# Kernel tuning notes

Measured on AMD Instinct MI355X. Metric: run time of the kernel, lower is better.

The kernel has to match this reference:

```python
"""One layer of a bidirectional hybrid encoder (Hymba-style parallel head groups), applied to two request batches with the same weights.

Layer:
  x = x + 1/2 * SwiGLU_1(RMSNorm(x))
  h = RMSNorm(x); [hgrn cols | attn cols] = h @ w_in
  x = x + concat(HGRN2_bidir(hgrn cols), WindowGQA(attn cols)) @ w_out
  x = x + 1/2 * SwiGLU_2(RMSNorm(x))

Inputs: x_prompt (BATCH, SEQ, D_MODEL), x_sample (DEC_BATCH, DEC_SEQ, D_MODEL), stacked per-layer weights.
Outputs: (y_prompt (BATCH, SEQ, D_MODEL), y_sample (DEC_BATCH, DEC_SEQ, D_MODEL)).
"""
import math
import jax, jax.numpy as jnp
from jax import lax
import numpy as np

D_MODEL = 1024
BATCH = 2
SEQ = 8192
DEPTH = 1
DEC_BATCH = 8
DEC_SEQ = 8192

MIX_WIDTH = D_MODEL
HG_WIDTH = MIX_WIDTH // 2
HG_EXPAND = 128
HG_HEADS = HG_WIDTH // HG_EXPAND
HG_DV = HG_WIDTH // HG_HEADS
HG_CHUNK = 64
AT_WIDTH = MIX_WIDTH - HG_WIDTH
AT_HEAD_DIM = 64
AT_HEADS = AT_WIDTH // AT_HEAD_DIM
AT_KV_HEADS = 2
WINDOW = 128
BLOCK = 128
ROPE_THETA = 10000.0
D_FF = 2816
EPS = 1e-6
N_IN = 5 * HG_WIDTH + AT_WIDTH + 2 * AT_KV_HEADS * AT_HEAD_DIM


def rmsnorm(x, g):
    xf = x.astype(jnp.float32)
    y = xf * lax.rsqrt(jnp.mean(xf * xf, axis=-1, keepdims=True) + EPS)
    return (y * g.astype(jnp.float32)).astype(x.dtype)


def swiglu(x, wi, wo):
    gu = x @ wi.astype(x.dtype)
    gate, up = jnp.split(gu, 2, axis=-1)
    return (jax.nn.silu(gate) * up) @ wo.astype(x.dtype)


def gla_scan(q, k, v, logf):
    """Chunkwise S_t = diag(f_t) S_{t-1} + k_t^T v_t, o_t = S_t^T q_t.
    q, k, logf: [B,S,H,DK]; v: [B,S,H,DV] (float32). Returns [B,S,H,DV]."""
    B, S, H, DK = q.shape
    DV = v.shape[-1]
    C = HG_CHUNK
    N = S // C

    def to_chunks(a):
        return a.reshape(B, N, C, H, a.shape[-1]).transpose(1, 0, 3, 2, 4)

    qc, kc, vc, fc = to_chunks(q), to_chunks(k), to_chunks(v), to_chunks(logf)
    causal = jnp.tril(jnp.ones((C, C), dtype=bool))[:, :, None]

    def step(state, inp):
        qi, ki, vi, fi = inp
        b = jnp.cumsum(fi, axis=2)
        o_inter = jnp.einsum('bhtk,bhkv->bhtv', qi * jnp.exp(b), state)
        diff = b[:, :, :, None, :] - b[:, :, None, :, :]
        decay = jnp.exp(jnp.where(causal, diff, -jnp.inf))
        A = jnp.einsum('bhtk,bhsk,bhtsk->bhts', qi, ki, decay)
        o_intra = jnp.einsum('bhts,bhsv->bhtv', A, vi)
        b_last = b[:, :, -1:, :]
        new_state = jnp.exp(b_last[:, :, 0, :])[..., None] * state + jnp.einsum(
            'bhsk,bhsv->bhkv', ki * jnp.exp(b_last - b), vi)
        return new_state, o_inter + o_intra

    s0 = jnp.zeros((B, H, DK, DV), jnp.float32)
    _, o = lax.scan(step, s0, (qc, kc, vc, fc))
    return o.transpose(1, 0, 3, 2, 4).reshape(B, S, H, DV)


def hgrn2_bidir(hq, hf_fwd, hf_bwd, hi, hg, lb_fwd, lb_bwd, out_norm):
    """HGRN2 with state expansion, one scan per direction, directions summed. Inputs [B,S,HG_WIDTH]."""
    B, S, _ = hq.shape
    heads = lambda a: a.reshape(B, S, HG_HEADS, -1)
    q = heads(jax.nn.silu(hq.astype(jnp.float32)))
    v = heads(hi.astype(jnp.float32))

    def gates(fpre, lb):
        f = lb + (1.0 - lb) * jax.nn.sigmoid(fpre.astype(jnp.float32))
        return heads(jnp.log(f)), heads(1.0 - f)

    logf_f, k_f = gates(hf_fwd, lb_fwd)
    logf_b, k_b = gates(hf_bwd, lb_bwd)
    o_f = gla_scan(q, k_f, v, logf_f)
    flip = lambda a: jnp.flip(a, axis=1)
    o_b = flip(gla_scan(flip(q), flip(k_b), flip(v), flip(logf_b)))
    o = o_f + o_b
    o = o * lax.rsqrt(jnp.mean(o * o, axis=-1, keepdims=True) + EPS) * out_norm.astype(jnp.float32)
    o = o.reshape(B, S, HG_WIDTH) * jax.nn.silu(hg.astype(jnp.float32))
    return o.astype(hq.dtype)


def rope(x, cos, sin):
    x1, x2 = jnp.split(x, 2, axis=-1)
    return jnp.concatenate([x1 * cos - x2 * sin, x2 * cos + x1 * sin], axis=-1)


def window_gqa(aq, ak, av, q_norm, k_norm, sink):
    """Bidirectional windowed GQA (|t-s| <= WINDOW) with per-head sink logit, banded blocks.
    aq: [B,S,AT_WIDTH]; ak, av: [B,S,AT_KV_HEADS*AT_HEAD_DIM]."""
    B, S, _ = aq.shape
    dt = aq.dtype
    NB = S // BLOCK
    G = AT_HEADS // AT_KV_HEADS
    q = aq.reshape(B, S, AT_HEADS, AT_HEAD_DIM)
    k = ak.reshape(B, S, AT_KV_HEADS, AT_HEAD_DIM)
    v = av.reshape(B, S, AT_KV_HEADS, AT_HEAD_DIM)
    pos = jnp.arange(S, dtype=jnp.float32)
    inv_freq = ROPE_THETA ** (-jnp.arange(0, AT_HEAD_DIM, 2, dtype=jnp.float32) / AT_HEAD_DIM)
    ang = pos[:, None] * inv_freq[None, :]
    cos, sin = jnp.cos(ang)[:, None, :], jnp.sin(ang)[:, None, :]
    q = rope(rmsnorm(q, q_norm).astype(jnp.float32), cos, sin).astype(dt)
    k = rope(rmsnorm(k, k_norm).astype(jnp.float32), cos, sin).astype(dt)

    qb = q.reshape(B, NB, BLOCK, AT_KV_HEADS, G, AT_HEAD_DIM)
    padw = ((0, 0), (BLOCK, BLOCK), (0, 0), (0, 0))

    def band(a):
        ap = jnp.pad(a, padw).reshape(B, NB + 2, BLOCK, AT_KV_HEADS, AT_HEAD_DIM)
        return jnp.concatenate([ap[:, :-2], ap[:, 1:-1], ap[:, 2:]], axis=2)

    kb, vb = band(k), band(v)
    scale = 1.0 / math.sqrt(AT_HEAD_DIM)
    s = jnp.einsum('bnqhgd,bnkhd->bnhgqk', qb, kb, preferred_element_type=jnp.float32) * scale
    kpos = jnp.arange(3 * BLOCK) - BLOCK
    rel = kpos[None, :] - jnp.arange(BLOCK)[:, None]
    abs_k = jnp.arange(NB)[:, None, None] * BLOCK + kpos[None, None, :]
    mask = (jnp.abs(rel) <= WINDOW)[None] & (abs_k >= 0) & (abs_k < S)
    s = jnp.where(mask[None, :, None, None], s, -jnp.inf)
    sink_l = sink.astype(jnp.float32).reshape(AT_KV_HEADS, G)[None, None, :, :, None, None]
    m = jnp.maximum(jnp.max(s, axis=-1, keepdims=True), sink_l)
    p = jnp.exp(s - m)
    p = p / (jnp.sum(p, axis=-1, keepdims=True) + jnp.exp(sink_l - m))
    o = jnp.einsum('bnhgqk,bnkhd->bnqhgd', p.astype(dt), vb)
    return o.reshape(B, S, AT_WIDTH)


def setup_inputs(seed: int = 0) -> dict:
    key = jax.random.key(seed)
    ks = jax.random.split(key, 17)
    nrm = lambda k, shape, s: jax.random.normal(k, shape, jnp.float32) * s
    gain = lambda k, shape: 1.0 + nrm(k, shape, 0.05)
    return {
        "x_prompt": nrm(ks[0], (BATCH, SEQ, D_MODEL), 1.0),
        "x_sample": nrm(ks[1], (DEC_BATCH, DEC_SEQ, D_MODEL), 1.0),
        "ffn1_norm": gain(ks[2], (DEPTH, D_MODEL)),
        "ffn1_wi": nrm(ks[3], (DEPTH, D_MODEL, 2 * D_FF), D_MODEL ** -0.5),
        "ffn1_wo": nrm(ks[4], (DEPTH, D_FF, D_MODEL), D_FF ** -0.5),
        "mix_norm": gain(ks[5], (DEPTH, D_MODEL)),
        "w_in": nrm(ks[6], (DEPTH, D_MODEL, N_IN), D_MODEL ** -0.5),
        "hg_lb_fwd": nrm(ks[7], (DEPTH + 1, HG_WIDTH), 0.5),
        "hg_lb_bwd": nrm(ks[8], (DEPTH + 1, HG_WIDTH), 0.5),
        "hg_out_norm": gain(ks[9], (DEPTH, HG_DV)),
        "q_norm": gain(ks[10], (DEPTH, AT_HEAD_DIM)),
        "k_norm": gain(ks[11], (DEPTH, AT_HEAD_DIM)),
        "attn_sink": nrm(ks[12], (DEPTH, AT_HEADS), 0.5),
        "w_out": nrm(ks[13], (DEPTH, MIX_WIDTH, D_MODEL), MIX_WIDTH ** -0.5),
        "ffn2_norm": gain(ks[14], (DEPTH, D_MODEL)),
        "ffn2_wi": nrm(ks[15], (DEPTH, D_MODEL, 2 * D_FF), D_MODEL ** -0.5),
        "ffn2_wo": nrm(ks[16], (DEPTH, D_FF, D_MODEL), D_FF ** -0.5),
    }


def reference(x_prompt, x_sample, ffn1_norm, ffn1_wi, ffn1_wo, mix_norm, w_in, hg_lb_fwd, hg_lb_bwd,
              hg_out_norm, q_norm, k_norm, attn_sink, w_out, ffn2_norm, ffn2_wi, ffn2_wo):
    lb_f_all = jnp.cumsum(jax.nn.softmax(hg_lb_fwd.astype(jnp.float32), axis=0), axis=0)
    lb_b_all = jnp.cumsum(jax.nn.softmax(hg_lb_bwd.astype(jnp.float32), axis=0), axis=0)
    splits = np.cumsum([HG_WIDTH] * 5 + [AT_WIDTH, AT_KV_HEADS * AT_HEAD_DIM])

    def trunk(x):
        for l in range(DEPTH):
            x = x + 0.5 * swiglu(rmsnorm(x, ffn1_norm[l]), ffn1_wi[l], ffn1_wo[l])
            h = rmsnorm(x, mix_norm[l])
            proj = h @ w_in[l].astype(h.dtype)
            hq, hf_f, hf_b, hi, hg, aq, ak, av = jnp.split(proj, splits, axis=-1)
            o_hg = hgrn2_bidir(hq, hf_f, hf_b, hi, hg, lb_f_all[l], lb_b_all[l], hg_out_norm[l])
            o_at = window_gqa(aq, ak, av, q_norm[l], k_norm[l], attn_sink[l])
            mixed = jnp.concatenate([o_hg, o_at], axis=-1)
            x = x + mixed @ w_out[l].astype(x.dtype)
            x = x + 0.5 * swiglu(rmsnorm(x, ffn2_norm[l]), ffn2_wi[l], ffn2_wo[l])
        return x

    y_prompt = trunk(x_prompt)
    y_sample = trunk(x_sample)
    return (y_prompt, y_sample)
```

## Files before the change

kernel.hip:

```cpp
#include <hip/hip_runtime.h>
#include <hip/hip_cooperative_groups.h>
#include <cstdio>
#include <cmath>
namespace cg = cooperative_groups;
constexpr int DM = 1024, SEQ = 8192, NSEQ = 10, MTOK = NSEQ * SEQ, NPROMPT = 2 * SEQ, DFF = 2816, NIN = 3328;
constexpr float EPSV = 1e-6f;
#include <hip/hip_runtime.h>
#include <cstdio>
#include <cstdint>
namespace pg8 {
#define PG8_LAS __attribute__((address_space(3)))
typedef unsigned short bf16_t;
typedef short bf16x8 __attribute__((ext_vector_type(8)));
typedef float f32x4 __attribute__((ext_vector_type(4)));
typedef unsigned u32x4 __attribute__((ext_vector_type(4)));
constexpr int BM = 256, BK = 64, HALF = 128, HTB = HALF * BK * 2  , STAGE_BYTES = 8 * HTB, NXCD = 8, WGM = 8;

__host__ __device__ __forceinline__ int lds_byte(int r, int c) { const int st = (r >> 4) * 2 + (c >> 5), rr = r & 15, cc = c & 31, ob = rr * 64 + cc * 2; return st * 1024 + (ob ^ (((ob >> 9) & 1) << 5)); }
__host__ __device__ __forceinline__ void stage_rc(int b, int& R, int& C) { const int st = b / 1024, sb = b % 1024, swz = sb ^ (((sb >> 9) & 1) << 5); R = (st >> 1) * 16 + swz / 64; C = (st & 1) * 32 + (swz % 64) / 2; }
__host__ __device__ __forceinline__ int perm32(int rho) { const int n = rho >> 4, i = rho & 15; return 8 * (i >> 2) + 4 * n + (i & 3); }

struct Unit { int pm, pn; };
struct Gemm { const bf16_t* A; const bf16_t* Bt; int M, N, K; };

// ... 233 lines not shown
#pragma unroll
            for (int b = 0; b < 2; ++b)
#pragma unroll
                for (int m = 0; m < 4; ++m)
#pragma unroll
                    for (int n = 0; n < 2; ++n) acc[a][b][m][n] = (f32x4){0.f, 0.f, 0.f, 0.f};
        cur = nxt; cA = nA; cB = nB; ++ui;
        if constexpr (ALIGN_EPI) { if (wr == 1) PG8_BAR; }
    }
    PG8_WAIT_V(0);
    if constexpr (!ALIGN_EPI) { if (wr == 0) PG8_BAR; }
    PG8_BAR;
    if constexpr (Epi::AFTER_DRAIN) { E.fused(acc, cur, wr, wc, fr, fq, lds, wid, lane); S.done(cur); }
#undef PG8_SA
#undef PG8_SB
#undef PG8_STAGE
#undef PG8_LDA
#undef PG8_LDB
#undef PG8_MMA
#undef PG8_WAIT_V
#undef PG8_WAIT_L
#undef PG8_BAR
#undef PG8_SCHED
}
}

#define LAS __attribute__((address_space(3)))
#define DI __device__ __forceinline__
typedef unsigned short bf16;
typedef short bf16x8 __attribute__((ext_vector_type(8)));
typedef float f32x4 __attribute__((ext_vector_type(4)));
typedef float f32x16 __attribute__((ext_vector_type(16)));
typedef unsigned u32x4 __attribute__((ext_vector_type(4)));
typedef unsigned u32x2 __attribute__((ext_vector_type(2)));
#define MFMA32(a, b, c) __builtin_amdgcn_mfma_f32_32x32x16_bf16((a), (b), (c), 0, 0, 0)
#define LDS_WAIT() asm volatile("s_waitcnt lgkmcnt(0)" ::: "memory")

constexpr int NTHREADS = 512, NWAVES = 8;
constexpr int LDS_BYTES = 155648;
constexpr int WQ_OFF = LDS_BYTES - 64;
constexpr int HGW = 512, NATT_UNITS = NSEQ * 2 * (SEQ / 64), NSCAN_UNITS = NSEQ * 16;
constexpr size_t MiB = 1u << 20;
constexpr size_t WS_WI1 = 0, WS_WO1 = 12 * MiB, WS_WIN = 18 * MiB, WS_WOUT = 25 * MiB, WS_WI2 = 27 * MiB, WS_WO2 = 39 * MiB;
constexpr size_t WS_ROPE = 45 * MiB;
constexpr size_t WS_RSTD = 48 * MiB;
constexpr size_t WS_SSQ = 49 * MiB;
constexpr size_t WS_LB = 55 * MiB;
constexpr size_t WS_CNT = 56 * MiB;
constexpr size_t WS_BARW = 57 * MiB;
constexpr size_t WS_XB = 64 * MiB;
constexpr size_t WS_BIG = 224 * MiB;
constexpr size_t WS_O = 744 * MiB;
constexpr size_t WS_VEC = 904 * MiB;
constexpr size_t WS_END = 920 * MiB;
static_assert((size_t)DM * 2 * DFF * 2 <= 12 * MiB && (size_t)DFF * DM * 2 <= 6 * MiB && (size_t)NIN * DM * 2 <= 7 * MiB, "weight map");
static_assert((size_t)MTOK * 16 * 4 <= 6 * MiB && (size_t)MTOK * DM * 2 == 160 * MiB && (size_t)MTOK * NIN * 2 <= 520 * MiB, "ws map");

struct Params {
    const float* xp; const float* xs; const float* ffn1_norm; const float* ffn1_wi; const float* ffn1_wo; const float* mix_norm; const float* w_in;
    const float* lb_fwd; const float* lb_bwd; const float* out_norm; const float* q_norm; const float* k_norm; const float* sink; const float* w_out;
    const float* ffn2_norm; const float* ffn2_wi; const float* ffn2_wo;
    float* out; unsigned char* ws;
    double inv_freq_rev[32];
    int ph_lo, ph_hi, coop, pad;
};

DI float bf2f(unsigned short b) { return __builtin_bit_cast(float, (unsigned)b << 16); }
DI float bflo(unsigned w) { return __builtin_bit_cast(float, w << 16); }
DI float bfhi(unsigned w) { return __builtin_bit_cast(float, w & 0xffff0000u); }
DI unsigned pk2(float lo, float hi) { return pg8::cvt_pk_bf16(lo, hi); }
DI unsigned short f2bf(float f) { unsigned u = __builtin_bit_cast(unsigned, f); u += 0x7fffu + ((u >> 16) & 1u); return (unsigned short)(u >> 16); }
DI float h2f(unsigned short h) { return (float)__builtin_bit_cast(_Float16, h); }
DI int crow(int reg, int h) { return (reg & 3) + 8 * (reg >> 2) + 4 * h; }
DI bf16x8 frag(const LAS unsigned char* base, int ld, int row0, int k0, int lane) { return *(const LAS bf16x8*)(base + ((row0 + (lane & 31)) * ld + k0 + 8 * (lane >> 5)) * 2); }
DI f32x16 zero16() { f32x16 z; for (int i = 0; i < 16; ++i) z[i] = 0.f; return z; }

DI void p0_transpose_item(const float* W, int K, int N, bf16* Wt, const float* gain, int perm, int item, LAS float* scr, int lane) {
    const int ntile = N / 64, nt = item % ntile, kt = item / ntile, k0 = kt * 64, n0 = nt * 64;
    int src = n0 + lane;
    if (perm == 1) { const int pn = n0 >> 8, bj = (n0 >> 7) & 1, i = n0 & 127; src = bj * DFF + pn * 128 + i + lane; }
    if (perm == 2 && n0 >= 2560) {
        const int np = n0 + lane - 2560, t = np >> 8, r = np & 255, bj = r >> 7, wc = (r >> 5) & 3, dd = r & 31;
        const int base = (t == 0) ? 2560 + wc * 64 : (t == 1) ? 2560 + (4 + wc) * 64 : (wc < 2 ? 3072 + wc * 64 : 3200 + (wc - 2) * 64);
        src = base + bj * 32 + dd; }
    float wv[64];
#pragma unroll
    for (int kk = 0; kk < 64; ++kk) wv[kk] = W[(size_t)(k0 + kk) * N + src];
    if (gain) {
#pragma unroll
        for (int kk = 0; kk < 64; kk += 4) { const f32x4 g4 = *(const f32x4*)(gain + k0 + kk); wv[kk] *= g4[0]; wv[kk + 1] *= g4[1]; wv[kk + 2] *= g4[2]; wv[kk + 3] *= g4[3]; } }
#pragma unroll
    for (int kk = 0; kk < 64; ++kk) scr[lane * 65 + kk] = wv[kk];
    LDS_WAIT();
    const int c = lane & 7;
#pragma unroll
    for (int j = 0; j < 8; ++j) { const int n = (lane >> 3) + 8 * j; const LAS float* s = scr + n * 65 + 8 * c;
        u32x4 o; o.x = pk2(s[0], s[1]); o.y = pk2(s[2], s[3]); o.z = pk2(s[4], s[5]); o.w = pk2(s[6], s[7]);
        *(u32x4*)(Wt + (size_t)(n0 + n) * K + k0 + 8 * c) = o; }
    LDS_WAIT();
}
DI void p0_prologue(const Params& p, LAS unsigned char* lds, int tid, int G, int bid) {
    const int lane = tid & 63, wave = tid >> 6, gw = bid * NWAVES + wave, NGW = G * NWAVES;
    unsigned char* ws = p.ws;
    LAS float* scr = (LAS float*)(lds + wave * 16640);
    constexpr int I_WI = (DM / 64) * (2 * DFF / 64), I_WO = (DFF / 64) * (DM / 64), I_IN = (DM / 64) * (NIN / 64), I_OUT = (DM / 64) * (DM / 64);
    constexpr int NITEMS = 2 * I_WI + 2 * I_WO + I_IN + I_OUT;
    for (int it = gw; it < NITEMS; it += NGW) {
// ... 2 lines not shown
        if (r < I_WI) { p0_transpose_item(p.ffn2_wi, DM, 2 * DFF, (bf16*)(ws + WS_WI2), p.ffn2_norm, 1, r, scr, lane); continue; } r -= I_WI;
        if (r < I_WO) { p0_transpose_item(p.ffn1_wo, DFF, DM, (bf16*)(ws + WS_WO1), nullptr, 0, r, scr, lane); continue; } r -= I_WO;
        if (r < I_WO) { p0_transpose_item(p.ffn2_wo, DFF, DM, (bf16*)(ws + WS_WO2), nullptr, 0, r, scr, lane); continue; } r -= I_WO;
        if (r < I_IN) { p0_transpose_item(p.w_in, DM, NIN, (bf16*)(ws + WS_WIN), p.mix_norm, 2, r, scr, lane); continue; } r -= I_IN;
        p0_transpose_item(p.w_out, DM, DM, (bf16*)(ws + WS_WOUT), nullptr, 0, r, scr, lane);
    }
    bf16* XB = (bf16*)(ws + WS_XB); float* RSTD = (float*)(ws + WS_RSTD);
    const int RPW = (MTOK + NGW - 1) / NGW;
    for (int row0_ = gw * RPW; row0_ < min((gw + 1) * RPW, MTOK); row0_ += 8) {
        f32x4 v[8][4]; bool on[8];
#pragma unroll
        for (int u = 0; u < 8; ++u) { const int row = row0_ + u; on[u] = row < min((gw + 1) * RPW, MTOK); const int rr = on[u] ? row : row0_;
            const float* xr = (rr < NPROMPT) ? p.xp + (size_t)rr * DM : p.xs + (size_t)(rr - NPROMPT) * DM;
#pragma unroll
            for (int j = 0; j < 4; ++j) v[u][j] = *(const f32x4*)(xr + 4 * lane + 256 * j); }
#pragma unroll
        for (int u = 0; u < 8; ++u) { if (!on[u]) continue; const int row = row0_ + u; float s = 0.f;
#pragma unroll
            for (int j = 0; j < 4; ++j) s += (v[u][j][0] * v[u][j][0] + v[u][j][1] * v[u][j][1]) + (v[u][j][2] * v[u][j][2] + v[u][j][3] * v[u][j][3]);
#pragma unroll
            for (int o = 32; o >= 1; o >>= 1) s += __shfl_xor(s, o);
            const float rsx = 1.0f / sqrtf(s * (1.0f / DM) + EPSV);
#pragma unroll
            for (int j = 0; j < 4; ++j) { u32x2 w; w.x = pk2(v[u][j][0] * rsx, v[u][j][1] * rsx); w.y = pk2(v[u][j][2] * rsx, v[u][j][3] * rsx); *(u32x2*)(XB + (size_t)row * DM + 4 * lane + 256 * j) = w; } }
    }
    float* ROPE = (float*)(ws + WS_ROPE);
    for (int i = bid * NTHREADS + tid; i < SEQ * 32; i += G * NTHREADS) { const int pos = i >> 5, fi = i & 31;
        const double rev = (double)pos * p.inv_freq_rev[fi]; const float fr = (float)(rev - rint(rev));
        ROPE[pos * 64 + fi] = __builtin_amdgcn_cosf(fr); ROPE[pos * 64 + 32 + fi] = __builtin_amdgcn_sinf(fr); }
    if (bid == 0) { float* LB = (float*)(ws + WS_LB);
        for (int c = tid; c < 2 * HGW; c += NTHREADS) { const float* a = (c < HGW) ? p.lb_fwd : p.lb_bwd; const int cc = c & (HGW - 1); LB[c] = 1.0f / (1.0f + expf(a[HGW + cc] - a[cc])); }
        if (tid < 8) *((unsigned*)(ws + WS_CNT) + 64 * tid) = 0u; }
}

typedef short s16x4 __attribute__((ext_vector_type(4)));
DI bf16x8 frag_tr(unsigned img, int ld, int s0, int c0, int lane) {
    const int i16 = lane & 15, q = i16 >> 2, pp = i16 & 3, blk = (lane >> 4) & 1, h = lane >> 5;
    const unsigned a0 = img + (unsigned)(((s0 + 8 * h + q) * ld + c0 + 16 * blk + 4 * pp) * 2), a1 = a0 + (unsigned)(8 * ld);
    s16x4 lo, hi;
    asm volatile("ds_read_b64_tr_b16 %0, %2\n\tds_read_b64_tr_b16 %1, %3\n\ts_waitcnt lgkmcnt(0)" : "=&v"(lo), "=&v"(hi) : "v"(a0), "v"(a1) : "memory");
    return __builtin_shufflevector(lo, hi, 0, 1, 2, 3, 4, 5, 6, 7);
}
template <int LD> DI void frag_tr4(bf16x8 (&f)[4], unsigned img, int s0, int c0, int lane) {
    const int i16 = lane & 15, q = i16 >> 2, pp = i16 & 3, blk = (lane >> 4) & 1, h = lane >> 5;
    const unsigned a0 = img + (unsigned)(((s0 + 8 * h + q) * LD + c0 + 16 * blk + 4 * pp) * 2);
    s16x4 r0, r1, r2, r3, r4, r5, r6, r7;
    asm volatile("ds_read_b64_tr_b16 %0, %8\n\tds_read_b64_tr_b16 %1, %8 offset:%9\n\tds_read_b64_tr_b16 %2, %8 offset:%10\n\tds_read_b64_tr_b16 %3, %8 offset:%11\n\t"
                 "ds_read_b64_tr_b16 %4, %8 offset:%12\n\tds_read_b64_tr_b16 %5, %8 offset:%13\n\tds_read_b64_tr_b16 %6, %8 offset:%14\n\tds_read_b64_tr_b16 %7, %8 offset:%15\n\ts_waitcnt lgkmcnt(0)"
                 : "=&v"(r0), "=&v"(r1), "=&v"(r2), "=&v"(r3), "=&v"(r4), "=&v"(r5), "=&v"(r6), "=&v"(r7)
                 : "v"(a0), "i"(8 * LD), "i"(32 * LD), "i"(40 * LD), "i"(64 * LD), "i"(72 * LD), "i"(96 * LD), "i"(104 * LD) : "memory");
    f[0] = __builtin_shufflevector(r0, r1, 0, 1, 2, 3, 4, 5, 6, 7); f[1] = __builtin_shufflevector(r2, r3, 0, 1, 2, 3, 4, 5, 6, 7);
    f[2] = __builtin_shufflevector(r4, r5, 0, 1, 2, 3, 4, 5, 6, 7); f[3] = __builtin_shufflevector(r6, r7, 0, 1, 2, 3, 4, 5, 6, 7);
}
constexpr int PP_Q = 0, PP_LF = 17408, PP_LB = 34816, PP_QB = 52224, PP_TOT = 69632;
DI void hgrn_prepass(const Params& p, LAS unsigned char* lds, int tid, int G, int bid) {
    bf16* PR = (bf16*)(p.ws + WS_BIG); bf16* QEB = (bf16*)p.out + (size_t)MTOK * DM; float* VEC = (float*)(p.ws + WS_VEC);
    const int r_a = tid >> 4, c_a = tid & 15, k = tid & 127, tq = tid >> 7;
    LAS float* TOT = (LAS float*)(lds + PP_TOT);
    u32x4 q0, q1, f0, f1, b0, b1;
#define PP_LOAD(u) do { const size_t rb = (size_t)((u) >> 2) * 64; const int hc = ((u) & 3) * 128 + 8 * c_a; const bf16* ra = PR + (rb + r_a) * NIN + hc; const bf16* rc = PR + (rb + r_a + 32) * NIN + hc; \
        q0 = *(const u32x4*)(ra); f0 = *(const u32x4*)(ra + 512); b0 = *(const u32x4*)(ra + 1024); q1 = *(const u32x4*)(rc); f1 = *(const u32x4*)(rc + 512); b1 = *(const u32x4*)(rc + 1024); } while (0)
    int unit = bid;
    if (unit < NSEQ * 128 * 4) PP_LOAD(unit);
    for (; unit < NSEQ * 128 * 4; unit += G) {
        { const int o0 = (r_a * 136 + 8 * c_a) * 2, o1 = ((r_a + 32) * 136 + 8 * c_a) * 2;
          *(LAS u32x4*)(lds + PP_Q + o0) = q0; *(LAS u32x4*)(lds + PP_Q + o1) = q1; *(LAS u32x4*)(lds + PP_LF + o0) = f0; *(LAS u32x4*)(lds + PP_LF + o1) = f1; *(LAS u32x4*)(lds + PP_LB + o0) = b0; *(LAS u32x4*)(lds + PP_LB + o1) = b1; }
        if (unit + G < NSEQ * 128 * 4) PP_LOAD(unit + G);
        __syncthreads();
        float q[16], lff[16], lfb[16], blf[16], blb[16];
#pragma unroll
        for (int i = 0; i < 16; ++i) { const int o = ((16 * tq + i) * 136 + k) * 2; q[i] = bf2f(*(const LAS unsigned short*)(lds + PP_Q + o)); lff[i] = h2f(*(const LAS unsigned short*)(lds + PP_LF + o)); lfb[i] = h2f(*(const LAS unsigned short*)(lds + PP_LB + o)); }
        { float run = 0.f;
#pragma unroll
          for (int i = 0; i < 16; ++i) { run += lff[i]; blf[i] = run; }
          TOT[tq * 128 + k] = run; run = 0.f;
#pragma unroll
          for (int i = 15; i >= 0; --i) { run += lfb[i]; blb[i] = run; }
          TOT[512 + tq * 128 + k] = run; }
        __syncthreads();
        { const float t0 = TOT[k], t1 = TOT[128 + k], t2 = TOT[256 + k], t3 = TOT[384 + k], u0 = TOT[512 + k], u1 = TOT[640 + k], u2 = TOT[768 + k], u3 = TOT[896 + k];
          const float offf = (tq > 0 ? t0 : 0.f) + (tq > 1 ? t1 : 0.f) + (tq > 2 ? t2 : 0.f), offb = (tq < 3 ? u3 : 0.f) + (tq < 2 ? u2 : 0.f) + (tq < 1 ? u1 : 0.f);
          const float bmid = t0 + t1, bmidb = u2 + u3;
#pragma unroll
          for (int i = 0; i < 16; ++i) { const int o = ((16 * tq + i) * 136 + k) * 2;
              const float bbf = blf[i] + offf, bbb = blb[i] + offb;
              const float qef = q[i] * __expf(bbf - bmid), kef = (1.0f - __expf(lff[i])) * __expf(bmid - bbf), qeb = q[i] * __expf(bbb - bmidb), keb = (1.0f - __expf(lfb[i])) * __expf(bmidb - bbb);
              const unsigned w1 = pk2(qef, kef), w2 = pk2(keb, qeb);
              *(LAS unsigned short*)(lds + PP_Q + o) = (unsigned short)(w1 & 0xffffu); *(LAS unsigned short*)(lds + PP_LF + o) = (unsigned short)(w1 >> 16); *(LAS unsigned short*)(lds + PP_LB + o) = (unsigned short)(w2 & 0xffffu); *(LAS unsigned short*)(lds + PP_QB + o) = (unsigned short)(w2 >> 16); }
          if (tq == 0) { float* vf = VEC + (size_t)(unit * 2) * 384; vf[k] = __expf(bmid); vf[128 + k] = __expf((t0 + t1) + (t2 + t3)); vf[256 + k] = __expf(t2 + t3);
                         vf[384 + k] = __expf(bmidb); vf[512 + k] = __expf((u0 + u1) + (u2 + u3)); vf[640 + k] = __expf(u0 + u1); } }
        __syncthreads();
        { const size_t rb = (size_t)(unit >> 2) * 64; const int hh = unit & 3, hc = hh * 128 + 8 * c_a; const int o0 = (r_a * 136 + 8 * c_a) * 2, o1 = ((r_a + 32) * 136 + 8 * c_a) * 2;
          bf16* ra = PR + (rb + r_a) * NIN + hc; bf16* rc = PR + (rb + r_a + 32) * NIN + hc;
          *(u32x4*)(ra) = *(const LAS u32x4*)(lds + PP_Q + o0); *(u32x4*)(rc) = *(const LAS u32x4*)(lds + PP_Q + o1);
          *(u32x4*)(ra + 512) = *(const LAS u32x4*)(lds + PP_LF + o0); *(u32x4*)(rc + 512) = *(const LAS u32x4*)(lds + PP_LF + o1);
          *(u32x4*)(ra + 1024) = *(const LAS u32x4*)(lds + PP_LB + o0); *(u32x4*)(rc + 1024) = *(const LAS u32x4*)(lds + PP_LB + o1);
          *(u32x4*)(QEB + (rb + r_a) * HGW + hc) = *(const LAS u32x4*)(lds + PP_QB + o0); *(u32x4*)(QEB + (rb + r_a + 32) * HGW + hc) = *(const LAS u32x4*)(lds + PP_QB + o1); }
        __syncthreads();
    }
#undef PP_LOAD
}

constexpr int S2_QE = 0, S2_KE = 17408, S2_V = 34816, S2_VECO = 44032, S2_BUF = 45568, S2_ST = 91136, S2_P = 108544;
DI void scan_unit2(const Params& p, LAS unsigned char* lds, unsigned lds32, int unit, int tid) {
    const int lane = tid & 63, wave = tid >> 6, h = lane >> 5, lr = lane & 31;
    const int b = unit >> 4, rem = unit & 15, hh = rem >> 2, dir = (rem >> 1) & 1, vh = rem & 1;
    const bf16* PR = (const bf16*)(p.ws + WS_BIG); const bf16* QEB = (const bf16*)p.out + (size_t)MTOK * DM; const float* VEC = (const float*)(p.ws + WS_VEC);
    bf16* OUT = (bf16*)(p.ws + WS_O) + (dir ? (size_t)MTOK * HGW : 0);
    const int colo = hh * 128 + vh * 64;
    const bf16* qsrc = dir ? QEB + hh * 128 : PR + hh * 128; const size_t qstride = dir ? HGW : NIN;
    const bf16* ksrc = PR + (dir ? 1024 : 512) + hh * 128; const bf16* vsrc = PR + 1536 + hh * 128 + vh * 64;
    for (int i = tid; i < 17408 / 4; i += NTHREADS) ((LAS unsigned*)(lds + S2_ST))[i] = 0u;
    f32x16 st = zero16();
    const int r_a = tid >> 4, c_a = tid & 15, r_v = tid >> 3, c_v = tid & 7;
    const int vi2 = wave >> 2, ki = wave & 3, kc = ki * 32 + lr, ti = (wave - 4) >> 1, vi = (wave - 4) & 1;
    const int ati = dir ? (wave > 1) : (wave > 0), asi = dir ? (wave > 0) : (wave > 1);
    u32x4 pq0, pq1, pk0, pk1, pv, pvec = (u32x4){0u, 0u, 0u, 0u};
#define S2_CH(i) (dir ? (SEQ / 64 - 1 - (i)) : (i))
#define S2_ROW0(i) ((size_t)b * SEQ + (size_t)S2_CH(i) * 64)
#define S2_VEC(i) (VEC + (size_t)((((b * 128 + S2_CH(i)) * 4 + hh) * 2 + dir)) * 384)
#define S2_LOAD(i) do { const size_t rb = S2_ROW0(i); pq0 = *(const u32x4*)(qsrc + (rb + r_a) * qstride + 8 * c_a); pq1 = *(const u32x4*)(qsrc + (rb + r_a + 32) * qstride + 8 * c_a); \
        pk0 = *(const u32x4*)(ksrc + (rb + r_a) * NIN + 8 * c_a); pk1 = *(const u32x4*)(ksrc + (rb + r_a + 32) * NIN + 8 * c_a); pv = *(const u32x4*)(vsrc + (rb + r_v) * NIN + 8 * c_v); if (tid < 96) pvec = *(const u32x4*)(S2_VEC(i) + 4 * tid); } while (0)
#define S2_STASH(bf) do { LAS unsigned char* bb_ = lds + (bf) * S2_BUF; *(LAS u32x4*)(bb_ + S2_QE + (r_a * 136 + 8 * c_a) * 2) = pq0; *(LAS u32x4*)(bb_ + S2_QE + ((r_a + 32) * 136 + 8 * c_a) * 2) = pq1; \
        *(LAS u32x4*)(bb_ + S2_KE + (r_a * 136 + 8 * c_a) * 2) = pk0; *(LAS u32x4*)(bb_ + S2_KE + ((r_a + 32) * 136 + 8 * c_a) * 2) = pk1; *(LAS u32x4*)(bb_ + S2_V + (r_v * 72 + 8 * c_v) * 2) = pv; if (tid < 96) *(LAS u32x4*)(bb_ + S2_VECO + 16 * tid) = pvec; } while (0)
    S2_LOAD(0); S2_STASH(0); S2_LOAD(1);
    for (int i = 0; i < SEQ / 64; ++i) {
        const int cur = i & 1; const LAS unsigned char* bufc = lds + cur * S2_BUF; const unsigned buf32 = lds32 + (unsigned)(cur * S2_BUF);
        __syncthreads();
        if (i + 1 < SEQ / 64) S2_STASH(cur ^ 1);
        if (i + 2 < SEQ / 64) S2_LOAD(i + 2);
        f32x16 oacc = zero16();
        if (wave < 3) { f32x16 a = zero16(), a2 = zero16(); bf16x8 fa[8], fb[8];
#pragma unroll
            for (int ks = 0; ks < 8; ++ks) { fa[ks] = frag(bufc + S2_KE, 136, asi * 32, ks * 16, lane); fb[ks] = frag(bufc + S2_QE, 136, ati * 32, ks * 16, lane); }
            __builtin_amdgcn_sched_barrier(0);
#pragma unroll
            for (int ks = 0; ks < 8; ks += 2) { a = MFMA32(fa[ks], fb[ks], a); a2 = MFMA32(fa[ks + 1], fb[ks + 1], a2); }
#pragma unroll
            for (int r = 0; r < 16; ++r) a[r] += a2[r];
            const int t = ati * 32 + lr;
#pragma unroll
            for (int g = 0; g < 4; ++g) { float v[4];
#pragma unroll
                for (int j = 0; j < 4; ++j) { const int s = asi * 32 + 8 * g + 4 * h + j; const bool keep = dir ? (s >= t) : (s <= t); v[j] = keep ? a[4 * g + j] : 0.f; }
                u32x2 w; w.x = pk2(v[0], v[1]); w.y = pk2(v[2], v[3]); *(LAS u32x2*)(lds + S2_P + (t * 72 + asi * 32 + 8 * g + 4 * h) * 2) = w; }
        } else if (wave >= 4) { bf16x8 fa[8], fb[8]; f32x16 o2 = zero16();
#pragma unroll
            for (int ks = 0; ks < 8; ++ks) { fa[ks] = frag(lds + S2_ST, 136, vi * 32, ks * 16, lane); fb[ks] = frag(bufc + S2_QE, 136, ti * 32, ks * 16, lane); }
            __builtin_amdgcn_sched_barrier(0);
#pragma unroll
            for (int ks = 0; ks < 8; ks += 2) { oacc = MFMA32(fa[ks], fb[ks], oacc); o2 = MFMA32(fa[ks + 1], fb[ks + 1], o2); }
#pragma unroll
            for (int r = 0; r < 16; ++r) oacc[r] += o2[r];
        }
        __syncthreads();
        if (wave >= 4) {
            bf16x8 vf[4]; frag_tr4<72>(vf, buf32 + S2_V, 0, vi * 32, lane);
            const int ks0 = dir ? 2 * ti : 0, ks1 = dir ? 4 : 2 * (ti + 1); u32x4 pfr[4];
#pragma unroll
            for (int ks = 0; ks < 4; ++ks) { pfr[ks] = __builtin_bit_cast(u32x4, frag(lds + S2_P, 72, ti * 32, ks * 16, lane)); }
            __builtin_amdgcn_sched_barrier(0);
#pragma unroll
            for (int ks = 0; ks < 4; ++ks) { const bool on = (ks >= ks0 && ks < ks1); u32x4 pw_ = pfr[ks]; pw_.x = on ? pw_.x : 0u; pw_.y = on ? pw_.y : 0u; pw_.z = on ? pw_.z : 0u; pw_.w = on ? pw_.w : 0u;
                oacc = MFMA32(vf[ks], __builtin_bit_cast(bf16x8, pw_), oacc); }
            bf16* op = OUT + (S2_ROW0(i) + ti * 32 + lr) * HGW + colo + vi * 32 + 4 * h;
#pragma unroll
            for (int g = 0; g < 4; ++g) { u32x2 w; w.x = (unsigned)f2bf(oacc[4 * g]) | ((unsigned)f2bf(oacc[4 * g + 1]) << 16); w.y = (unsigned)f2bf(oacc[4 * g + 2]) | ((unsigned)f2bf(oacc[4 * g + 3]) << 16); *(u32x2*)(op + 8 * g) = w; }
        }
        { const float dk_c = ((const LAS float*)(bufc + S2_VECO))[128 + kc], c2_c = ((const LAS float*)(bufc + S2_VECO))[256 + kc], em_n = ((const LAS float*)(lds + (cur ^ 1) * S2_BUF + S2_VECO))[kc];
          bf16x8 kf[4], v0[4]; frag_tr4<136>(kf, buf32 + S2_KE, 0, ki * 32, lane); frag_tr4<72>(v0, buf32 + S2_V, 0, vi2 * 32, lane); f32x16 u0 = zero16();
#pragma unroll
          for (int ks = 0; ks < 4; ++ks) u0 = MFMA32(v0[ks], kf[ks], u0);
#pragma unroll
          for (int r = 0; r < 16; ++r) { st[r] = st[r] * dk_c + c2_c * u0[r]; *(LAS unsigned short*)(lds + S2_ST + ((vi2 * 32 + crow(r, h)) * 136 + kc) * 2) = f2bf(st[r] * em_n); } }
    }
    __syncthreads();
#undef S2_CH
#undef S2_ROW0
#undef S2_VEC
#undef S2_LOAD
#undef S2_STASH
}

DI void attn_prepass(const Params& p, int tid, int G, int bid) {
    bf16* PR = (bf16*)(p.ws + WS_BIG); const float* ROPE = (const float*)(p.ws + WS_ROPE);
    const int c = tid & 7; const unsigned total = (unsigned)MTOK * 10u * 8u, stride = (unsigned)G * NTHREADS;
    const f32x4 qg0 = *(const f32x4*)(p.q_norm + 8 * c), qg1 = *(const f32x4*)(p.q_norm + 8 * c + 4), kg0 = *(const f32x4*)(p.k_norm + 8 * c), kg1 = *(const f32x4*)(p.k_norm + 8 * c + 4);
    for (unsigned base = (unsigned)bid * NTHREADS; base < total; base += 4u * stride) {
        bf16* ptr[4]; u32x4 w[4]; f32x4 c0[4], c1[4], s0[4], s1[4]; int hvv[4]; bool on[4];
#pragma unroll
        for (int u = 0; u < 4; ++u) { const unsigned bu = base + (unsigned)u * stride; on[u] = bu < total; const unsigned hvi = ((on[u] ? bu : base) + (unsigned)tid) >> 3;
            const int row = (int)(hvi / 10u), hv = (int)(hvi - (unsigned)row * 10u), pos = row & (SEQ - 1); hvv[u] = hv;
            ptr[u] = PR + (size_t)row * NIN + (hv < 8 ? 2560 + hv * 64 : 3072 + (hv - 8) * 64) + 8 * c; w[u] = *(const u32x4*)ptr[u];
            const float* rt = ROPE + pos * 64 + 8 * (c & 3); c0[u] = *(const f32x4*)(rt); c1[u] = *(const f32x4*)(rt + 4); s0[u] = *(const f32x4*)(rt + 32); s1[u] = *(const f32x4*)(rt + 36); }
#pragma unroll
        for (int u = 0; u < 4; ++u) { if (!on[u]) continue;
            const int hv = hvv[u];
            float x[8] = {bflo(w[u].x), bfhi(w[u].x), bflo(w[u].y), bfhi(w[u].y), bflo(w[u].z), bfhi(w[u].z), bflo(w[u].w), bfhi(w[u].w)};
            float ss = 0.f;
#pragma unroll
            for (int j = 0; j < 8; ++j) ss += x[j] * x[j];
            ss += __shfl_xor(ss, 1); ss += __shfl_xor(ss, 2); ss += __shfl_xor(ss, 4);
            const float rs = __builtin_amdgcn_rsqf(ss * (1.0f / 64.0f) + EPSV) * (hv < 8 ? 0.125f : 1.0f);
            float y[8];
#pragma unroll
            for (int j = 0; j < 8; ++j) { const float gq = (j < 4 ? qg0[j] : qg1[j - 4]), gk = (j < 4 ? kg0[j] : kg1[j - 4]); x[j] = x[j] * rs * (hv < 8 ? gq : gk); }
#pragma unroll
            for (int j = 0; j < 8; ++j) { const float pr = __shfl_xor(x[j], 4); const float cs = (j < 4 ? c0[u][j] : c1[u][j - 4]), sn = (j < 4 ? s0[u][j] : s1[u][j - 4]); y[j] = (c < 4) ? (x[j] * cs - pr * sn) : (x[j] * cs + pr * sn); }
            u32x4 o; o.x = pk2(y[0], y[1]); o.y = pk2(y[2], y[3]); o.z = pk2(y[4], y[5]); o.w = pk2(y[6], y[7]);
            *(u32x4*)ptr[u] = o; }
    }
}
constexpr int AT_KS = 0, AT_VS = 46080, AT_PW = 92160;
struct AttnRegs { u32x4 kw[5], vw[5]; };
DI void attn_load(const Params& p, int unit, int tid, AttnRegs& r) {
    const int b = unit >> 8, g = (unit >> 7) & 1, qb = unit & 127, key0 = qb * 64 - 128;
    const bf16* PR = (const bf16*)(p.ws + WS_BIG);
#pragma unroll
    for (int it = 0; it < 5; ++it) { const int item = tid + it * NTHREADS, kk = item >> 3, c = item & 7, pos = key0 + kk; const bool valid = pos >= 0 && pos < SEQ; const int pc = valid ? pos : 0;
        const bf16* rp = PR + ((size_t)b * SEQ + pc) * NIN + g * 64 + 8 * c; r.kw[it] = *(const u32x4*)(rp + 3072); r.vw[it] = *(const u32x4*)(rp + 3200);
        if (!valid) { r.kw[it] = (u32x4){0u, 0u, 0u, 0u}; r.vw[it] = r.kw[it]; } }
}
DI void attn_stash(LAS unsigned char* lds, int tid, const AttnRegs& r) {
#pragma unroll
    for (int it = 0; it < 5; ++it) { const int item = tid + it * NTHREADS, kk = item >> 3, c = item & 7;
        *(LAS u32x4*)(lds + AT_KS + (kk * 72 + 8 * c) * 2) = r.kw[it]; *(LAS u32x4*)(lds + AT_VS + (kk * 72 + 8 * c) * 2) = r.vw[it]; }
}
DI void attn_unit(const Params& p, LAS unsigned char* lds, unsigned lds32, int unit, int tid) {
    const int lane = tid & 63, wave = tid >> 6, h = lane >> 5, lr = lane & 31;
    const int b = unit >> 8, g = (unit >> 7) & 1, qb = unit & 127, q0 = qb * 64, key0 = q0 - 128;
    const bf16* PR = (const bf16*)(p.ws + WS_BIG);
    bf16* MIX = (bf16*)p.out;
    const int hd = wave >> 1, qs = wave & 1, head = g * 4 + hd, qpos = q0 + 32 * qs + lr; const size_t qrow = (size_t)b * SEQ + qpos;
// ... 266 lines not shown
```

Measured before the change: 4.074 ms.

## Precompute masked intra-chunk scores in prepass and double-buffer scan state

Moves the causal q·k intra-chunk score matrix (P) computation out of the sequential HGRN scan into the parallel prepass, storing masked bf16 P tiles in workspace and in spare output memory. The scan then streams P like the other operands and drops one barrier per chunk by double-buffering the state tile and keeping per-chunk decay vectors in a three-slot ring. This shortens the serial critical path of the scan at the cost of extra global writes and reads for P tiles and a larger LDS footprint.

```diff
diff --git a/kernel.hip b/kernel.hip
--- a/kernel.hip
+++ b/kernel.hip
@@ -309,7 +309,8 @@
 constexpr size_t WS_BIG = 224 * MiB;
 constexpr size_t WS_O = 744 * MiB;
 constexpr size_t WS_VEC = 904 * MiB;
-constexpr size_t WS_END = 920 * MiB;
+constexpr size_t WS_PF = 920 * MiB;
+constexpr size_t WS_END = 1000 * MiB;
 static_assert((size_t)DM * 2 * DFF * 2 <= 12 * MiB && (size_t)DFF * DM * 2 <= 6 * MiB && (size_t)NIN * DM * 2 <= 7 * MiB, "weight map");
 static_assert((size_t)MTOK * 16 * 4 <= 6 * MiB && (size_t)MTOK * DM * 2 == 160 * MiB && (size_t)MTOK * NIN * 2 <= 520 * MiB, "ws map");
 
@@ -418,7 +419,7 @@
     f[0] = __builtin_shufflevector(r0, r1, 0, 1, 2, 3, 4, 5, 6, 7); f[1] = __builtin_shufflevector(r2, r3, 0, 1, 2, 3, 4, 5, 6, 7);
     f[2] = __builtin_shufflevector(r4, r5, 0, 1, 2, 3, 4, 5, 6, 7); f[3] = __builtin_shufflevector(r6, r7, 0, 1, 2, 3, 4, 5, 6, 7);
 }
-constexpr int PP_Q = 0, PP_LF = 17408, PP_LB = 34816, PP_QB = 52224, PP_TOT = 69632;
+constexpr int PP_Q = 0, PP_LF = 17408, PP_LB = 34816, PP_QB = 52224, PP_TOT = 69632, PP_PF = 73728, PP_PB = 82944;
 DI void hgrn_prepass(const Params& p, LAS unsigned char* lds, int tid, int G, int bid) {
     bf16* PR = (bf16*)(p.ws + WS_BIG); bf16* QEB = (bf16*)p.out + (size_t)MTOK * DM; float* VEC = (float*)(p.ws + WS_VEC);
     const int r_a = tid >> 4, c_a = tid & 15, k = tid & 127, tq = tid >> 7;
@@ -456,95 +457,104 @@
           if (tq == 0) { float* vf = VEC + (size_t)(unit * 2) * 384; vf[k] = __expf(bmid); vf[128 + k] = __expf((t0 + t1) + (t2 + t3)); vf[256 + k] = __expf(t2 + t3);
                          vf[384 + k] = __expf(bmidb); vf[512 + k] = __expf((u0 + u1) + (u2 + u3)); vf[640 + k] = __expf(u0 + u1); } }
         __syncthreads();
+        { const int wv_ = tid >> 6, ln_ = tid & 63, hh_ = ln_ >> 5, lr_ = ln_ & 31;
+          if (wv_ < 6) { const int d_ = wv_ >= 3, w_ = wv_ - 3 * d_; const int ati = d_ ? (w_ > 1) : (w_ > 0), asi = d_ ? (w_ > 0) : (w_ > 1);
+              const LAS unsigned char* qi_ = lds + (d_ ? PP_QB : PP_Q); const LAS unsigned char* ki_ = lds + (d_ ? PP_LB : PP_LF); f32x16 a_ = zero16();
+#pragma unroll
+              for (int ks = 0; ks < 8; ++ks) a_ = MFMA32(frag(ki_, 136, asi * 32, ks * 16, ln_), frag(qi_, 136, ati * 32, ks * 16, ln_), a_);
+              const int t_ = ati * 32 + lr_;
+#pragma unroll
+              for (int g = 0; g < 4; ++g) { float v_[4];
+#pragma unroll
+                  for (int j = 0; j < 4; ++j) { const int s_ = asi * 32 + 8 * g + 4 * hh_ + j; const bool keep = d_ ? (s_ >= t_) : (s_ <= t_); v_[j] = keep ? a_[4 * g + j] : 0.f; }
+                  u32x2 w_2; w_2.x = pk2(v_[0], v_[1]); w_2.y = pk2(v_[2], v_[3]); *(LAS u32x2*)(lds + (d_ ? PP_PB : PP_PF) + (t_ * 72 + asi * 32 + 8 * g + 4 * hh_) * 2) = w_2; } } }
+        __syncthreads();
         { const size_t rb = (size_t)(unit >> 2) * 64; const int hh = unit & 3, hc = hh * 128 + 8 * c_a; const int o0 = (r_a * 136 + 8 * c_a) * 2, o1 = ((r_a + 32) * 136 + 8 * c_a) * 2;
           bf16* ra = PR + (rb + r_a) * NIN + hc; bf16* rc = PR + (rb + r_a + 32) * NIN + hc;
           *(u32x4*)(ra) = *(const LAS u32x4*)(lds + PP_Q + o0); *(u32x4*)(rc) = *(const LAS u32x4*)(lds + PP_Q + o1);
           *(u32x4*)(ra + 512) = *(const LAS u32x4*)(lds + PP_LF + o0); *(u32x4*)(rc + 512) = *(const LAS u32x4*)(lds + PP_LF + o1);
           *(u32x4*)(ra + 1024) = *(const LAS u32x4*)(lds + PP_LB + o0); *(u32x4*)(rc + 1024) = *(const LAS u32x4*)(lds + PP_LB + o1);
-          *(u32x4*)(QEB + (rb + r_a) * HGW + hc) = *(const LAS u32x4*)(lds + PP_QB + o0); *(u32x4*)(QEB + (rb + r_a + 32) * HGW + hc) = *(const LAS u32x4*)(lds + PP_QB + o1); }
+          *(u32x4*)(QEB + (rb + r_a) * HGW + hc) = *(const LAS u32x4*)(lds + PP_QB + o0); *(u32x4*)(QEB + (rb + r_a + 32) * HGW + hc) = *(const LAS u32x4*)(lds + PP_QB + o1);
+          { const int pr_ = tid >> 3, pc_ = tid & 7; bf16* PF_ = (bf16*)(p.ws + WS_PF) + (size_t)unit * 4096; bf16* PB_ = (bf16*)p.out + (size_t)MTOK * DM + (size_t)MTOK * HGW + (size_t)unit * 4096;
+            *(u32x4*)(PF_ + pr_ * 64 + 8 * pc_) = *(const LAS u32x4*)(lds + PP_PF + (pr_ * 72 + 8 * pc_) * 2); *(u32x4*)(PB_ + pr_ * 64 + 8 * pc_) = *(const LAS u32x4*)(lds + PP_PB + (pr_ * 72 + 8 * pc_) * 2); } }
         __syncthreads();
     }
 #undef PP_LOAD
 }
 
-constexpr int S2_QE = 0, S2_KE = 17408, S2_V = 34816, S2_VECO = 44032, S2_BUF = 45568, S2_ST = 91136, S2_P = 108544;
+constexpr int S2_QE = 0, S2_KE = 17408, S2_V = 34816, S2_PB = 44032, S2_BUF = 53248, S2_ST = 106496  , S2_VECR = 141312  ;
 DI void scan_unit2(const Params& p, LAS unsigned char* lds, unsigned lds32, int unit, int tid) {
     const int lane = tid & 63, wave = tid >> 6, h = lane >> 5, lr = lane & 31;
     const int b = unit >> 4, rem = unit & 15, hh = rem >> 2, dir = (rem >> 1) & 1, vh = rem & 1;
     const bf16* PR = (const bf16*)(p.ws + WS_BIG); const bf16* QEB = (const bf16*)p.out + (size_t)MTOK * DM; const float* VEC = (const float*)(p.ws + WS_VEC);
+    const bf16* PIM = dir ? (const bf16*)p.out + (size_t)MTOK * DM + (size_t)MTOK * HGW : (const bf16*)(p.ws + WS_PF);
     bf16* OUT = (bf16*)(p.ws + WS_O) + (dir ? (size_t)MTOK * HGW : 0);
     const int colo = hh * 128 + vh * 64;
     const bf16* qsrc = dir ? QEB + hh * 128 : PR + hh * 128; const size_t qstride = dir ? HGW : NIN;
     const bf16* ksrc = PR + (dir ? 1024 : 512) + hh * 128; const bf16* vsrc = PR + 1536 + hh * 128 + vh * 64;
-    for (int i = tid; i < 17408 / 4; i += NTHREADS) ((LAS unsigned*)(lds + S2_ST))[i] = 0u;
+    for (int i = tid; i < 2 * 17408 / 4; i += NTHREADS) ((LAS unsigned*)(lds + S2_ST))[i] = 0u;
     f32x16 st = zero16();
     const int r_a = tid >> 4, c_a = tid & 15, r_v = tid >> 3, c_v = tid & 7;
     const int vi2 = wave >> 2, ki = wave & 3, kc = ki * 32 + lr, ti = (wave - 4) >> 1, vi = (wave - 4) & 1;
-    const int ati = dir ? (wave > 1) : (wave > 0), asi = dir ? (wave > 0) : (wave > 1);
-    u32x4 pq0, pq1, pk0, pk1, pv, pvec = (u32x4){0u, 0u, 0u, 0u};
+    u32x4 pq0, pq1, pk0, pk1, pv, pp, pvec = (u32x4){0u, 0u, 0u, 0u};
 #define S2_CH(i) (dir ? (SEQ / 64 - 1 - (i)) : (i))
 #define S2_ROW0(i) ((size_t)b * SEQ + (size_t)S2_CH(i) * 64)
 #define S2_VEC(i) (VEC + (size_t)((((b * 128 + S2_CH(i)) * 4 + hh) * 2 + dir)) * 384)
 #define S2_LOAD(i) do { const size_t rb = S2_ROW0(i); pq0 = *(const u32x4*)(qsrc + (rb + r_a) * qstride + 8 * c_a); pq1 = *(const u32x4*)(qsrc + (rb + r_a + 32) * qstride + 8 * c_a); \
-        pk0 = *(const u32x4*)(ksrc + (rb + r_a) * NIN + 8 * c_a); pk1 = *(const u32x4*)(ksrc + (rb + r_a + 32) * NIN + 8 * c_a); pv = *(const u32x4*)(vsrc + (rb + r_v) * NIN + 8 * c_v); if (tid < 96) pvec = *(const u32x4*)(S2_VEC(i) + 4 * tid); } while (0)
+        pk0 = *(const u32x4*)(ksrc + (rb + r_a) * NIN + 8 * c_a); pk1 = *(const u32x4*)(ksrc + (rb + r_a + 32) * NIN + 8 * c_a); pv = *(const u32x4*)(vsrc + (rb + r_v) * NIN + 8 * c_v); \
+        pp = *(const u32x4*)(PIM + (size_t)((b * 128 + S2_CH(i)) * 4 + hh) * 4096 + r_v * 64 + 8 * c_v); } while (0)
 #define S2_STASH(bf) do { LAS unsigned char* bb_ = lds + (bf) * S2_BUF; *(LAS u32x4*)(bb_ + S2_QE + (r_a * 136 + 8 * c_a) * 2) = pq0; *(LAS u32x4*)(bb_ + S2_QE + ((r_a + 32) * 136 + 8 * c_a) * 2) = pq1; \
-        *(LAS u32x4*)(bb_ + S2_KE + (r_a * 136 + 8 * c_a) * 2) = pk0; *(LAS u32x4*)(bb_ + S2_KE + ((r_a + 32) * 136 + 8 * c_a) * 2) = pk1; *(LAS u32x4*)(bb_ + S2_V + (r_v * 72 + 8 * c_v) * 2) = pv; if (tid < 96) *(LAS u32x4*)(bb_ + S2_VECO + 16 * tid) = pvec; } while (0)
-    S2_LOAD(0); S2_STASH(0); S2_LOAD(1);
+        *(LAS u32x4*)(bb_ + S2_KE + (r_a * 136 + 8 * c_a) * 2) = pk0; *(LAS u32x4*)(bb_ + S2_KE + ((r_a + 32) * 136 + 8 * c_a) * 2) = pk1; *(LAS u32x4*)(bb_ + S2_V + (r_v * 72 + 8 * c_v) * 2) = pv; \
+        *(LAS u32x4*)(bb_ + S2_PB + (r_v * 72 + 8 * c_v) * 2) = pp; } while (0)
+#define S2_VLOAD(i) do { if (tid < 96) pvec = *(const u32x4*)(S2_VEC(i) + 4 * tid); } while (0)
+#define S2_VSTASH(slot) do { if (tid < 96) *(LAS u32x4*)(lds + S2_VECR + (slot) * 1536 + 16 * tid) = pvec; } while (0)
+    S2_LOAD(0); S2_VLOAD(0); S2_STASH(0); S2_VSTASH(0); S2_VLOAD(1); S2_VSTASH(1); S2_LOAD(1); S2_VLOAD(2);
+    int sl0 = 0, sl1 = 1, sl2 = 2;
     for (int i = 0; i < SEQ / 64; ++i) {
         const int cur = i & 1; const LAS unsigned char* bufc = lds + cur * S2_BUF; const unsigned buf32 = lds32 + (unsigned)(cur * S2_BUF);
+        const LAS unsigned char* stc = lds + S2_ST + cur * 17408; LAS unsigned char* stn = lds + S2_ST + (cur ^ 1) * 17408;
         __syncthreads();
         if (i + 1 < SEQ / 64) S2_STASH(cur ^ 1);
-        if (i + 2 < SEQ / 64) S2_LOAD(i + 2);
-        f32x16 oacc = zero16();
-        if (wave < 3) { f32x16 a = zero16(), a2 = zero16(); bf16x8 fa[8], fb[8];
-#pragma unroll
-            for (int ks = 0; ks < 8; ++ks) { fa[ks] = frag(bufc + S2_KE, 136, asi * 32, ks * 16, lane); fb[ks] = frag(bufc + S2_QE, 136, ati * 32, ks * 16, lane); }
-            __builtin_amdgcn_sched_barrier(0);
-#pragma unroll
-            for (int ks = 0; ks < 8; ks += 2) { a = MFMA32(fa[ks], fb[ks], a); a2 = MFMA32(fa[ks + 1], fb[ks + 1], a2); }
-#pragma unroll
-            for (int r = 0; r < 16; ++r) a[r] += a2[r];
-            const int t = ati * 32 + lr;
-#pragma unroll
-            for (int g = 0; g < 4; ++g) { float v[4];
-#pragma unroll
-                for (int j = 0; j < 4; ++j) { const int s = asi * 32 + 8 * g + 4 * h + j; const bool keep = dir ? (s >= t) : (s <= t); v[j] = keep ? a[4 * g + j] : 0.f; }
-                u32x2 w; w.x = pk2(v[0], v[1]); w.y = pk2(v[2], v[3]); *(LAS u32x2*)(lds + S2_P + (t * 72 + asi * 32 + 8 * g + 4 * h) * 2) = w; }
-        } else if (wave >= 4) { bf16x8 fa[8], fb[8]; f32x16 o2 = zero16();
-#pragma unroll
-            for (int ks = 0; ks < 8; ++ks) { fa[ks] = frag(lds + S2_ST, 136, vi * 32, ks * 16, lane); fb[ks] = frag(bufc + S2_QE, 136, ti * 32, ks * 16, lane); }
-            __builtin_amdgcn_sched_barrier(0);
-#pragma unroll
-            for (int ks = 0; ks < 8; ks += 2) { oacc = MFMA32(fa[ks], fb[ks], oacc); o2 = MFMA32(fa[ks + 1], fb[ks + 1], o2); }
-#pragma unroll
-            for (int r = 0; r < 16; ++r) oacc[r] += o2[r];
-        }
-        __syncthreads();
-        if (wave >= 4) {
+        if (i + 2 < SEQ / 64) { S2_VSTASH(sl2); S2_LOAD(i + 2); }
+        if (i + 3 < SEQ / 64) S2_VLOAD(i + 3);
+        if (wave >= 4) { f32x16 oacc = zero16(), o2 = zero16();
+            { bf16x8 fa[8], fb[8];
+#pragma unroll
+              for (int ks = 0; ks < 8; ++ks) { fa[ks] = frag(stc, 136, vi * 32, ks * 16, lane); fb[ks] = frag(bufc + S2_QE, 136, ti * 32, ks * 16, lane); }
+              __builtin_amdgcn_sched_barrier(0);
+#pragma unroll
+              for (int ks = 0; ks < 8; ks += 2) { oacc = MFMA32(fa[ks], fb[ks], oacc); o2 = MFMA32(fa[ks + 1], fb[ks + 1], o2); } }
             bf16x8 vf[4]; frag_tr4<72>(vf, buf32 + S2_V, 0, vi * 32, lane);
             const int ks0 = dir ? 2 * ti : 0, ks1 = dir ? 4 : 2 * (ti + 1); u32x4 pfr[4];
 #pragma unroll
-            for (int ks = 0; ks < 4; ++ks) { pfr[ks] = __builtin_bit_cast(u32x4, frag(lds + S2_P, 72, ti * 32, ks * 16, lane)); }
+            for (int ks = 0; ks < 4; ++ks) { pfr[ks] = __builtin_bit_cast(u32x4, frag(bufc + S2_PB, 72, ti * 32, ks * 16, lane)); }
             __builtin_amdgcn_sched_barrier(0);
 #pragma unroll
-            for (int ks = 0; ks < 4; ++ks) { const bool on = (ks >= ks0 && ks < ks1); u32x4 pw_ = pfr[ks]; pw_.x = on ? pw_.x : 0u; pw_.y = on ? pw_.y : 0u; pw_.z = on ? pw_.z : 0u; pw_.w = on ? pw_.w : 0u;
-                oacc = MFMA32(vf[ks], __builtin_bit_cast(bf16x8, pw_), oacc); }
+            for (int ks = 0; ks < 4; ks += 2) {
+#pragma unroll
+                for (int kk = 0; kk < 2; ++kk) { const bool on = (ks + kk >= ks0 && ks + kk < ks1); u32x4 pw_ = pfr[ks + kk]; pw_.x = on ? pw_.x : 0u; pw_.y = on ? pw_.y : 0u; pw_.z = on ? pw_.z : 0u; pw_.w = on ? pw_.w : 0u;
+                    if (kk == 0) oacc = MFMA32(vf[ks + kk], __builtin_bit_cast(bf16x8, pw_), oacc); else o2 = MFMA32(vf[ks + kk], __builtin_bit_cast(bf16x8, pw_), o2); } }
+#pragma unroll
+            for (int r = 0; r < 16; ++r) oacc[r] += o2[r];
             bf16* op = OUT + (S2_ROW0(i) + ti * 32 + lr) * HGW + colo + vi * 32 + 4 * h;
 #pragma unroll
             for (int g = 0; g < 4; ++g) { u32x2 w; w.x = (unsigned)f2bf(oacc[4 * g]) | ((unsigned)f2bf(oacc[4 * g + 1]) << 16); w.y = (unsigned)f2bf(oacc[4 * g + 2]) | ((unsigned)f2bf(oacc[4 * g + 3]) << 16); *(u32x2*)(op + 8 * g) = w; }
         }
-        { const float dk_c = ((const LAS float*)(bufc + S2_VECO))[128 + kc], c2_c = ((const LAS float*)(bufc + S2_VECO))[256 + kc], em_n = ((const LAS float*)(lds + (cur ^ 1) * S2_BUF + S2_VECO))[kc];
+        { const LAS float* vc_ = (const LAS float*)(lds + S2_VECR + sl0 * 1536); const float dk_c = vc_[128 + kc], c2_c = vc_[256 + kc], em_n = ((const LAS float*)(lds + S2_VECR + sl1 * 1536))[kc];
           bf16x8 kf[4], v0[4]; frag_tr4<136>(kf, buf32 + S2_KE, 0, ki * 32, lane); frag_tr4<72>(v0, buf32 + S2_V, 0, vi2 * 32, lane); f32x16 u0 = zero16();
 #pragma unroll
           for (int ks = 0; ks < 4; ++ks) u0 = MFMA32(v0[ks], kf[ks], u0);
 #pragma unroll
-          for (int r = 0; r < 16; ++r) { st[r] = st[r] * dk_c + c2_c * u0[r]; *(LAS unsigned short*)(lds + S2_ST + ((vi2 * 32 + crow(r, h)) * 136 + kc) * 2) = f2bf(st[r] * em_n); } }
+          for (int r = 0; r < 16; ++r) { st[r] = st[r] * dk_c + c2_c * u0[r]; *(LAS unsigned short*)(stn + ((vi2 * 32 + crow(r, h)) * 136 + kc) * 2) = f2bf(st[r] * em_n); } }
+        { const int t_ = sl0; sl0 = sl1; sl1 = sl2; sl2 = t_; }
     }
     __syncthreads();
 #undef S2_CH
 #undef S2_ROW0
 #undef S2_VEC
 #undef S2_LOAD
+#undef S2_VLOAD
+#undef S2_VSTASH
 #undef S2_STASH
 }
 
```

Result: no change. 4.067 ms (-0.2%).
